# Kernel tuning notes

Hardware: AMD Instinct MI355X
Metric: run time of the kernel (lower is better)

The kernel has to match this reference:

```python
import math
import jax, jax.numpy as jnp
from jax import lax
import numpy as np

D_MODEL = 1024
BATCH = 8
SEQ = 2048
DEPTH = 1

PLE_DIM = 256
Q_BLOCK = 128

NSA_HEADS = 8
NSA_GROUPS = 2
NSA_HPG = NSA_HEADS // NSA_GROUPS
HEAD_DIM = 64
CMP_BLOCK = 32
CMP_STRIDE = 16
CMP_HIDDEN = 256
SEL_BLOCK = 64
SEL_TOPK = 8
WINDOW = 512
SEL_FORCE = 1.0e4

DIFF_HEADS = 4
DIFF_DH = 64
DIFF_VDIM = 2 * DIFF_DH

PEER_HEADS = 8
PEER_NKEYS = 128
PEER_NEXPERTS = PEER_NKEYS * PEER_NKEYS
PEER_DKEY = 256
PEER_TOPK = 16
PEER_CHUNK = 128

NSA_WIDTH = NSA_HEADS * HEAD_DIM
NSA_KV = NSA_GROUPS * HEAD_DIM
DIFF_QK = DIFF_HEADS * DIFF_DH
DIFF_WIDTH = DIFF_HEADS * DIFF_VDIM
IN_SPLITS = (NSA_WIDTH, 6 * NSA_KV, 3 * NSA_HEADS, 2 * DIFF_QK, 2 * DIFF_QK, DIFF_WIDTH, D_MODEL, D_MODEL)
IN_COLS = NSA_WIDTH + 6 * NSA_KV + 3 * NSA_HEADS + 4 * DIFF_QK + DIFF_WIDTH + 2 * D_MODEL

DEEPNORM_ALPHA = (2.0 * DEPTH) ** 0.25
DEEPNORM_BETA = (8.0 * DEPTH) ** -0.25
NEG = -1.0e30


def alibi_slopes(n):
    return jnp.exp2(-8.0 * jnp.arange(1, n + 1, dtype=jnp.float32) / n)


def layer_norm(x, g, b, eps=1e-5):
    xf = x.astype(jnp.float32)
    mu = jnp.mean(xf, axis=-1, keepdims=True)
    var = jnp.mean(jnp.square(xf - mu), axis=-1, keepdims=True)
    return ((xf - mu) * lax.rsqrt(var + eps) * g.astype(jnp.float32) + b.astype(jnp.float32)).astype(x.dtype)


def masked_softmax(s, mask):
    s = jnp.where(mask, s, NEG)
    m = jnp.max(s, axis=-1, keepdims=True)
    e = jnp.where(mask, jnp.exp(s - m), 0.0)
    return e / jnp.maximum(jnp.sum(e, axis=-1, keepdims=True), 1e-30)


def compress_kv(kv, pos_emb, w1, w2):
    S = kv.shape[2]
    nc = (S - CMP_BLOCK) // CMP_STRIDE + 1
    idx = jnp.arange(nc)[:, None] * CMP_STRIDE + jnp.arange(CMP_BLOCK)[None, :]
    blocks = kv[:, :, idx] + pos_emb
    flat = blocks.reshape(blocks.shape[:3] + (CMP_BLOCK * HEAD_DIM,))
    return jax.nn.gelu(flat @ w1, approximate=False) @ w2


def cmp_to_sel_weights(nc, n_sel):
    c0 = jnp.arange(nc)[:, None] * CMP_STRIDE
    s0 = jnp.arange(n_sel)[None, :] * SEL_BLOCK
    ov = jnp.minimum(c0 + CMP_BLOCK, s0 + SEL_BLOCK) - jnp.maximum(c0, s0)
    return jnp.clip(ov, 0, None).astype(jnp.float32) / CMP_BLOCK


def token_mixers(h, w_in, cmp_pos_k, cmp_pos_v, cmp_k_w1, cmp_k_w2, cmp_v_w1, cmp_v_w2,
                 lam_q1, lam_k1, lam_q2, lam_k2, diff_norm_g, w_branch_nsa, w_branch_diff, w_out, layer_idx):
    B, S, _ = h.shape
    dt = h.dtype
    f32 = jnp.float32
    nq = S // Q_BLOCK
    proj = h @ w_in
    cuts = np.cumsum(IN_SPLITS)[:-1].tolist()
    q_n, kv_n, g_n, q_d, k_d, v_d, gate_a, gate_b = jnp.split(proj, cuts, axis=-1)

    q_n = q_n.reshape(B, S, NSA_GROUPS, NSA_HPG, HEAD_DIM).transpose(0, 2, 3, 1, 4) * (HEAD_DIM ** -0.5)
    kv_n = kv_n.reshape(B, S, 6, NSA_GROUPS, HEAD_DIM).transpose(2, 0, 3, 1, 4)
    k_c, v_c, k_s, v_s, k_w, v_w = [kv_n[j] for j in range(6)]
    kc = compress_kv(k_c, cmp_pos_k, cmp_k_w1, cmp_k_w2)
    vc = compress_kv(v_c, cmp_pos_v, cmp_v_w1, cmp_v_w2)
    nc = kc.shape[2]
    c_end = jnp.arange(nc) * CMP_STRIDE + (CMP_BLOCK - 1)
    n_sel = S // SEL_BLOCK
    k_sel = min(SEL_TOPK, n_sel)
    sel_w = cmp_to_sel_weights(nc, n_sel)
    ks_blk = k_s.reshape(B, NSA_GROUPS, n_sel, SEL_BLOCK, HEAD_DIM)
    vs_blk = v_s.reshape(B, NSA_GROUPS, n_sel, SEL_BLOCK, HEAD_DIM)
    kw_pad = jnp.pad(k_w, ((0, 0), (0, 0), (WINDOW, 0), (0, 0)))
    vw_pad = jnp.pad(v_w, ((0, 0), (0, 0), (WINDOW, 0), (0, 0)))
    gates_n = jax.nn.sigmoid(g_n.reshape(B, nq, Q_BLOCK, NSA_GROUPS, NSA_HPG, 3)).transpose(1, 0, 3, 4, 2, 5)
    slopes_n = alibi_slopes(NSA_HEADS).reshape(NSA_GROUPS, NSA_HPG)[None, :, :, None, None]
    q_n_blk = jnp.moveaxis(q_n.reshape(B, NSA_GROUPS, NSA_HPG, nq, Q_BLOCK, HEAD_DIM), 3, 0)
    bi = jnp.arange(B)[:, None, None, None]
    gi = jnp.arange(NSA_GROUPS)[None, :, None, None]

    q_d = q_d.reshape(B, S, 2, DIFF_HEADS, DIFF_DH) * (DIFF_DH ** -0.5)
    k_d = k_d.reshape(B, S, 2, DIFF_HEADS, DIFF_DH)
    q1_blk = jnp.moveaxis(q_d[:, :, 0].transpose(0, 2, 1, 3).reshape(B, DIFF_HEADS, nq, Q_BLOCK, DIFF_DH), 2, 0)
    q2_blk = jnp.moveaxis(q_d[:, :, 1].transpose(0, 2, 1, 3).reshape(B, DIFF_HEADS, nq, Q_BLOCK, DIFF_DH), 2, 0)
    k1 = k_d[:, :, 0].transpose(0, 2, 1, 3)
    k2 = k_d[:, :, 1].transpose(0, 2, 1, 3)
    v_d = v_d.reshape(B, S, DIFF_HEADS, DIFF_VDIM).transpose(0, 2, 1, 3)
    lam_init = 0.8 - 0.6 * math.exp(-0.3 * layer_idx)
    lam = (jnp.exp(jnp.sum(lam_q1.astype(f32) * lam_k1.astype(f32)))
           - jnp.exp(jnp.sum(lam_q2.astype(f32) * lam_k2.astype(f32))) + lam_init)
    slopes_d = alibi_slopes(DIFF_HEADS)[None, :, None, None]
    key_pos = jnp.arange(S)
    norm_g = diff_norm_g.astype(f32)

    def block(args):
        i, qn, gn, qa, qb = args
        t = i * Q_BLOCK + jnp.arange(Q_BLOCK)
        dist_c = (t[:, None] - c_end[None, :]).astype(f32)
        s = jnp.einsum('bghqd,bgcd->bghqc', qn, kc).astype(f32) - slopes_n * dist_c
        p_cmp = masked_softmax(s, dist_c >= 0)
        o_cmp = jnp.einsum('bghqc,bgcd->bghqd', p_cmp.astype(dt), vc)
        imp = jnp.einsum('bghqc,cj->bgqj', p_cmp, sel_w)
        jb = jnp.arange(n_sel)[None, :]
        cur = (t // SEL_BLOCK)[:, None]
        allowed = jb * SEL_BLOCK <= t[:, None]
        forced = (jb == 0) | (jb == cur) | (jb == cur - 1)
        score = jnp.where(forced, SEL_FORCE, jnp.where(allowed, imp, -SEL_FORCE))
        _, sel = lax.top_k(score, k_sel)
        L = k_sel * SEL_BLOCK
        ks = ks_blk[bi, gi, sel].reshape(B, NSA_GROUPS, Q_BLOCK, L, HEAD_DIM)
        vs = vs_blk[bi, gi, sel].reshape(B, NSA_GROUPS, Q_BLOCK, L, HEAD_DIM)
        pos = (sel[..., None] * SEL_BLOCK + jnp.arange(SEL_BLOCK)).reshape(B, NSA_GROUPS, Q_BLOCK, L)
        dist_s = (t[None, None, :, None] - pos).astype(f32)[:, :, None]
        s = jnp.einsum('bghqd,bgqld->bghql', qn, ks).astype(f32) - slopes_n * dist_s
        o_slc = jnp.einsum('bghql,bgqld->bghqd', masked_softmax(s, dist_s >= 0).astype(dt), vs)
        kw = lax.dynamic_slice_in_dim(kw_pad, i * Q_BLOCK, WINDOW + Q_BLOCK, axis=2)
        vw = lax.dynamic_slice_in_dim(vw_pad, i * Q_BLOCK, WINDOW + Q_BLOCK, axis=2)
        wpos = i * Q_BLOCK - WINDOW + jnp.arange(WINDOW + Q_BLOCK)
        dist_w = t[:, None] - wpos[None, :]
        mask_w = (dist_w >= 0) & (dist_w < WINDOW) & (wpos[None, :] >= 0)
        s = jnp.einsum('bghqd,bgld->bghql', qn, kw).astype(f32) - slopes_n * dist_w.astype(f32)
        o_win = jnp.einsum('bghql,bgld->bghqd', masked_softmax(s, mask_w).astype(dt), vw)
        o_nsa = gn[..., 0:1] * o_cmp + gn[..., 1:2] * o_slc + gn[..., 2:3] * o_win
        o_nsa = o_nsa.transpose(0, 3, 1, 2, 4).reshape(B, Q_BLOCK, NSA_WIDTH)
        dist_d = (t[:, None] - key_pos[None, :]).astype(f32)
        mask_d = dist_d >= 0
        bias = -slopes_d * dist_d
        a1 = masked_softmax(jnp.einsum('bhqd,bhkd->bhqk', qa, k1).astype(f32) + bias, mask_d)
        a2 = masked_softmax(jnp.einsum('bhqd,bhkd->bhqk', qb, k2).astype(f32) + bias, mask_d)
        o = jnp.einsum('bhqk,bhkv->bhqv', (a1 - lam * a2).astype(dt), v_d).astype(f32)
        o = o * lax.rsqrt(jnp.mean(o * o, axis=-1, keepdims=True) + 1e-5) * norm_g * (1.0 - lam_init)
        o_diff = o.astype(dt).transpose(0, 2, 1, 3).reshape(B, Q_BLOCK, DIFF_WIDTH)
        return o_nsa, o_diff

    o_nsa, o_diff = lax.map(block, (jnp.arange(nq), q_n_blk, gates_n, q1_blk, q2_blk))
    o_nsa = jnp.moveaxis(o_nsa, 0, 1).reshape(B, S, NSA_WIDTH)
    o_diff = jnp.moveaxis(o_diff, 0, 1).reshape(B, S, DIFF_WIDTH)
    merged = (jax.nn.sigmoid(gate_a) * (o_nsa @ w_branch_nsa)
              + jax.nn.sigmoid(gate_b) * (o_diff @ w_branch_diff))
    return merged @ w_out


def peer_ffn(h, wq, subkeys1, subkeys2, u_tab, v_tab):
    B, S, D = h.shape
    f32 = jnp.float32
    q = (h @ wq).reshape(B, S, PEER_HEADS, 2, PEER_DKEY // 2)
    s1 = jnp.einsum('bshc,kc->bshk', q[:, :, :, 0], subkeys1).astype(f32)
    s2 = jnp.einsum('bshc,kc->bshk', q[:, :, :, 1], subkeys2).astype(f32)
    v1, i1 = lax.top_k(s1, PEER_TOPK)
    v2, i2 = lax.top_k(s2, PEER_TOPK)
    cand = (v1[..., :, None] + v2[..., None, :]).reshape(B, S, PEER_HEADS, PEER_TOPK * PEER_TOPK)
    cid = (i1[..., :, None] * PEER_NKEYS + i2[..., None, :]).reshape(B, S, PEER_HEADS, PEER_TOPK * PEER_TOPK)
    sc, pick = lax.top_k(cand, PEER_TOPK)
    eid = jnp.take_along_axis(cid, pick, axis=-1)
    g = jax.nn.softmax(sc, axis=-1).astype(h.dtype)
    n_chunk = (B * S) // PEER_CHUNK
    xs = h.reshape(n_chunk, PEER_CHUNK, D)
    es = eid.reshape(n_chunk, PEER_CHUNK, PEER_HEADS, PEER_TOPK)
    gs = g.reshape(n_chunk, PEER_CHUNK, PEER_HEADS, PEER_TOPK)

    def chunk(args):
        xc, ec, gc = args
        u = u_tab[ec]
        v = v_tab[ec]
        a = jax.nn.gelu(jnp.einsum('cd,chkd->chk', xc, u), approximate=False)
        return jnp.einsum('chk,chkd->cd', gc * a, v)

    return lax.map(chunk, (xs, es, gs)).reshape(B, S, D)


def setup_inputs(seed: int = 0) -> dict:
    key = jax.random.key(seed)
    ks = jax.random.split(key, 32)
    f32 = jnp.float32
    L = DEPTH

# ... rest of the reference not shown
```

## Files before the change

### kernel.hip

```cpp
#include <hip/hip_runtime.h>
#include <hip/hip_cooperative_groups.h>
#include <cstdio>
#include <cstring>
namespace cg = cooperative_groups;

#ifndef PHASE_MASK
#define PHASE_MASK 0x7ff
#endif
#ifndef REPEAT_MASK
#define REPEAT_MASK 0
#endif
#ifndef PROBE_SEL
#define PROBE_SEL 3
#endif
#ifndef EXTRA_SYNCS
#define EXTRA_SYNCS 0
#endif
#ifndef MULTI_LAUNCH
#define MULTI_LAUNCH 0
#endif

#define DI __device__ __forceinline__
typedef short bf16x8 __attribute__((ext_vector_type(8)));
typedef short s16x4 __attribute__((ext_vector_type(4)));
// ... 506 lines not shown
    const bf16_t* vbase = vT + ((size_t)(b * 768 + vrow + lr) * SEQ + lpart * 8);
    u32x4 rk, rv;
    int j = __builtin_ctz(tmask); tmask &= tmask - 1;
    rk = ldg16(kbase + (size_t)j * 64 * PJ); rv = ldg16(vbase + j * 64);
    __syncthreads();
    *(u32x4*)(sK + lr * 144 + lpart * 16) = rk; *(u32x4*)(sK + 9216 + lr * 144 + lpart * 16) = rv;
    __syncthreads();
    int st = 0;
#pragma unroll 1
    while (true) {
      const bool more = (tmask != 0u);
      int jn = 0;
      if (more) { jn = __builtin_ctz(tmask); tmask &= tmask - 1; rk = ldg16(kbase + (size_t)jn * 64 * PJ); rv = ldg16(vbase + jn * 64); }
      const unsigned char* cK = sK + st * 18432;
      f32x16 sc2[2];
      qk64(sc2, cK, 144, q, l32, h);
      const bool sel = (br == 0) ? (((mask >> j) & 1u) != 0u) : true;
      const int tw0 = qb * 64 + qt * 32;
      const bool fast = (br == 0) ? (j < cur && __builtin_amdgcn_ballot_w64(!sel) == 0ull)
                                  : (j * 64 + 63 <= tw0 && j * 64 >= tw0 + 31 - 511);
      softmax64<2>(sc2, m, l, o, t, j * 64, slope2, !fast, sel, hi, h);
      pv64<2>(o, sc2, cK + 9216, 144, 0, l32, h);
      if (!more) break;
      unsigned char* nK = sK + (st ^ 1) * 18432;
      *(u32x4*)(nK + lr * 144 + lpart * 16) = rk; *(u32x4*)(nK + 9216 + lr * 144 + lpart * 16) = rv;
      __syncthreads();
      st ^= 1; j = jn;
    }
    l += __shfl_xor(l, 32);
    const float scl = (br == 0 ? g1 : g2) / fmaxf(l, 1.0e-30f);
    comb[0] += o[0] * scl; comb[1] += o[1] * scl;
  }
  bf16_t* on = (bf16_t*)(P.ws + R_ONSA) + token * 512 + head * 64;
#pragma unroll
  for (int dvt = 0; dvt < 2; ++dvt)
#pragma unroll
    for (int gq = 0; gq < 4; ++gq) {
      u32x2 v = {pack2(comb[dvt][4 * gq], comb[dvt][4 * gq + 1]), pack2(comb[dvt][4 * gq + 2], comb[dvt][4 * gq + 3])};
      *(u32x2*)(on + dvt * 32 + 8 * gq + 4 * h) = v;
    }
}

DI void diff_item(const Params& P, int item, unsigned char* smem) {
  const int tid = threadIdx.x, lane = tid & 63, w = __builtin_amdgcn_readfirstlane(tid >> 6), l32 = lane & 31, h = lane >> 5;
  const int qb = item & 15, bh = item >> 4, b = bh >> 2, head = bh & 3;
  const int map = w >> 2, qt = w & 3;
  const int t = qb * 128 + qt * 32 + l32;
  const size_t token = (size_t)b * SEQ + t;
  const float slope2 = exp2f(-2.f * (float)(head + 1)) * 1.44269504f;
  const bf16_t* proj = (const bf16_t*)(P.ws + R_PROJ);
  const bf16_t* vT = (const bf16_t*)(P.ws + R_VT);
  unsigned char* sK1 = smem; unsigned char* sK2 = smem + 9216; unsigned char* sV = smem + 18432;
  bf16x8 q[4];
#pragma unroll
  for (int ks = 0; ks < 4; ++ks) q[ks] = *(const bf16x8*)(proj + token * PJ + 1024 + map * 256 + head * 64 + ks * 16 + h * 8);
  float m = MINIT, l = 0.f;
  f32x16 o[4];
#pragma unroll
  for (int d = 0; d < 4; ++d) o[d] = zero16();
  const int tmax_w = qb * 128 + qt * 32 + 31;
  const int lr = tid >> 3, lpart = tid & 7;
  const bf16_t* kbase = proj + ((size_t)b * SEQ + lr) * PJ + 1536 + head * 64 + lpart * 8;
  const bf16_t* vbase0 = vT + ((size_t)(b * 768 + 256 + head * 128 + lr) * SEQ + lpart * 8);
  const bf16_t* vbase1 = vbase0 + (size_t)64 * SEQ;
  const int nj = 2 * qb + 2;
#pragma unroll 1
  for (int j = 0; j < nj; ++j) {
    __syncthreads();
    {
      const size_t ko = (size_t)j * 64 * PJ; const int vo = j * 64;
      const u32x4 rk1 = ldg16(kbase + ko), rk2 = ldg16(kbase + ko + 256), rv0 = ldg16(vbase0 + vo), rv1 = ldg16(vbase1 + vo);
      *(u32x4*)(sK1 + lr * 144 + lpart * 16) = rk1; *(u32x4*)(sK2 + lr * 144 + lpart * 16) = rk2;
      *(u32x4*)(sV + lr * 144 + lpart * 16) = rv0; *(u32x4*)(sV + (64 + lr) * 144 + lpart * 16) = rv1;
    }
    __syncthreads();
    if (j * 64 <= tmax_w) {
      f32x16 sc2[2];
      qk64(sc2, map ? sK2 : sK1, 144, q, l32, h);
      softmax64<4>(sc2, m, l, o, t, j * 64, slope2, !(j * 64 + 63 <= tmax_w - 31), true, 0x7fffffff, h);
      pv64<4>(o, sc2, sV, 144, 0, l32, h);
    }
  }
  l += __shfl_xor(l, 32);
  const float inv = 1.f / fmaxf(l, 1.0e-30f);
  __syncthreads();
  float* ex = (float*)smem;
  if (map == 1) {
#pragma unroll
    for (int d = 0; d < 4; ++d)
#pragma unroll
      for (int i = 0; i < 16; ++i) ex[(qt * 64 + d * 16 + i) * 64 + lane] = o[d][i] * inv;
  }
  __syncthreads();
  if (map == 0) {
    const float lam = __uint_as_float(__hip_atomic_load((const unsigned*)(P.ws + SM_LAM), __ATOMIC_RELAXED, __HIP_MEMORY_SCOPE_AGENT));
    float ss = 0.f;
#pragma unroll
    for (int d = 0; d < 4; ++d)
#pragma unroll
      for (int i = 0; i < 16; ++i) {
        const float v = o[d][i] * inv - lam * ex[(qt * 64 + d * 16 + i) * 64 + lane];
        o[d][i] = v; ss += v * v;
      }
    ss += __shfl_xor(ss, 32);
    const float r = rsqrtf(ss * (1.f / 128.f) + 1.0e-5f) * 0.8f;
    const float* ng = P.in[13];
    bf16_t* od = (bf16_t*)(P.ws + R_ODIFF) + token * 512 + head * 128;
#pragma unroll
    for (int d = 0; d < 4; ++d)
#pragma unroll
      for (int gq = 0; gq < 4; ++gq) {
        const int dv = d * 32 + 8 * gq + 4 * h;
        const f32x4 gg = *(const f32x4*)(ng + dv);
        u32x2 v = {pack2(o[d][4 * gq] * r * gg[0], o[d][4 * gq + 1] * r * gg[1]), pack2(o[d][4 * gq + 2] * r * gg[2], o[d][4 * gq + 3] * r * gg[3])};
        *(u32x2*)(od + dv) = v;
      }
  }
}

DI void fp8_conv_item(const Params& P, int item);
#ifndef ATTN_SEL
#define ATTN_SEL 3
#endif
DI void phase_queue(const Params& P, unsigned char* smem, unsigned* qctr, const bool dyn) {
  const int ng = (P.ntiles_t - P.ntiles_early + 7) >> 3;
  const int nm = 512 + ng;
  const int total = 32 + 512 + nm;
  volatile int* sidx = (volatile int*)(smem + LDS_GEMM + 32);
  int idx = blockIdx.x;
  while (true) {
    if (dyn) {
      __syncthreads();
      if (threadIdx.x == 0) *sidx = (int)__hip_atomic_fetch_add(qctr, 1u, __ATOMIC_RELAXED, __HIP_MEMORY_SCOPE_AGENT);
      __syncthreads();
      idx = *sidx;
    }
    if (idx >= total) break;
    if (idx < 32) cmp1_tile(P, idx, smem);
    else {
      const int j = idx - 32;
      int kind, it;
      if (j < 1024) { kind = j & 1; it = j >> 1; } else { kind = 1; it = j - 512; }
      if (kind == 0) {
        if (ATTN_SEL & 1) { const int bh = it & 31, qb = 15 - (it >> 5); diff_item(P, bh * 16 + qb, smem); }
      } else if (it < 512) fp8_conv_item(P, it);
      else {
        const int t0 = P.ntiles_early + (it - 512) * 8;
        for (int tt = t0; tt < min(t0 + 8, P.ntiles_t); ++tt) transpose_tile(P, tt, smem);
      }
    }
    if (!dyn) idx += gridDim.x;
  }
}
DI void phase_nsa(const Params& P, unsigned char* smem) {
  if (ATTN_SEL & 2) {
#pragma unroll 1
    for (int i2 = blockIdx.x; i2 < 512; i2 += gridDim.x) {
      const int bg = i2 & 15, qb = (i2 < 256) ? 31 - (i2 >> 4) : (i2 >> 4) - 16;
      nsa_item(P, bg * 32 + qb, smem);
    }
  }
}

DI void phase_merge(const Params& P, unsigned char* smem) {
  const bf16_t* xb = (const bf16_t*)(P.ws + WS_XB);
  const bf16_t* wg = (const bf16_t*)(P.ws + WS_WGATE);
  const bf16_t* wbn = (const bf16_t*)(P.ws + WS_WBN);
  const bf16_t* wbd = (const bf16_t*)(P.ws + WS_WBD);
  const bf16_t* onsa = (const bf16_t*)(P.ws + R_ONSA);
  const bf16_t* odiff = (const bf16_t*)(P.ws + R_ODIFF);
  bf16_t* merged = (bf16_t*)(P.ws + R_MERGED);
#pragma unroll 1
  for (int tile = blockIdx.x; tile < 64 * 8; tile += gridDim.x) {
    const int mt = tile >> 3, nt = tile & 7, m0 = mt * 256, n0 = nt * 128;
    unsigned resp[2][2][8];
    unsigned gp[2][2][8];
    f32x16 va[2][2];
#pragma unroll
    for (int br = 0; br < 2; ++br) {
      zero_acc(va);
      const bf16_t* wgb = wg + (size_t)br * 1024 * DM;
      gemm_kloop<2, 2, false>(va, 16,
        [&](int r, int ko, int kt) { return ldg16(xb + (size_t)(m0 + r) * DM + kt * 64 + ko); },
        [&](int r, int ko, int kt) { return ldg16(wgb + (size_t)(n0 + r) * DM + kt * 64 + ko); }, smem);
#pragma unroll
      for (int tm = 0; tm < 2; ++tm)
#pragma unroll
        for (int tn = 0; tn < 2; ++tn)
#pragma unroll
          for (int i = 0; i < 8; ++i) gp[tm][tn][i] = pack2(sigmoidf_(va[tm][tn][2 * i]), sigmoidf_(va[tm][tn][2 * i + 1]));
      zero_acc(va);
      const bf16_t* oa = br ? odiff : onsa; const bf16_t* wb = br ? wbd : wbn;
      gemm_kloop<2, 2, false>(va, 8,
        [&](int r, int ko, int kt) { return ldg16(oa + (size_t)(m0 + r) * 512 + kt * 64 + ko); },
        [&](int r, int ko, int kt) { return ldg16(wb + (size_t)(n0 + r) * 512 + kt * 64 + ko); }, smem);
#pragma unroll
      for (int tm = 0; tm < 2; ++tm)
#pragma unroll
        for (int tn = 0; tn < 2; ++tn)
#pragma unroll
          for (int i = 0; i < 8; ++i) {
            const float p0 = bflo(gp[tm][tn][i]) * va[tm][tn][2 * i], p1 = bfhi(gp[tm][tn][i]) * va[tm][tn][2 * i + 1];
            if (br == 0) resp[tm][tn][i] = pack2(p0, p1);
            else { va[tm][tn][2 * i] = bflo(resp[tm][tn][i]) + p0; va[tm][tn][2 * i + 1] = bfhi(resp[tm][tn][i]) + p1; }
          }
    }
    gemm_epi_rows<2, 2>(va, smem, [&](int m, int n, f32x4 v) {
      u32x2 o = {pack2(v[0], v[1]), pack2(v[2], v[3])};
      *(u32x2*)(merged + (size_t)(m0 + m) * DM + n0 + n) = o;
    });
  }
}
DI void phase_outproj(const Params& P, unsigned char* smem) {
  const bf16_t* merged = (const bf16_t*)(P.ws + R_MERGED);
  const bf16_t* wo = (const bf16_t*)(P.ws + WS_WOUT);
  const float* x = P.in[0];
  for (int tile = blockIdx.x; tile < 64 * 8; tile += gridDim.x) {
    const int mt = tile >> 3, nt = tile & 7, m0 = mt * 256, n0 = nt * 128;
    f32x16 acc[2][2]; zero_acc(acc);
    gemm_kloop<2, 2>(acc, 16,
      [&](int r, int ko, int kt) { return ldg16(merged + (size_t)(m0 + r) * DM + kt * 64 + ko); },
      [&](int r, int ko, int kt) { return ldg16(wo + (size_t)(n0 + r) * DM + kt * 64 + ko); }, smem);
    gemm_epi_rows<2, 2>(acc, smem, [&](int m, int n, f32x4 v) {
      const size_t o = (size_t)(m0 + m) * DM + n0 + n;
      const f32x4 xv = *(const f32x4*)(x + o);
      *(f32x4*)(P.out + o) = xv * LN_ALPHA + v;
    });
  }
}
DI float wave_sum(float v) {
#pragma unroll
  for (int off = 32; off >= 1; off >>= 1) v += __shfl_xor(v, off);
  return v;
}
DI void phase_ln1(const Params& P) {
  const int tid = threadIdx.x, lane = tid & 63, w = tid >> 6;
  const float* gam = P.in[17]; const float* bet = P.in[18];
  bf16_t* hb = (bf16_t*)(P.ws + WS_XB);
  for (int row = blockIdx.x * 8 + w; row < T; row += gridDim.x * 8) {
    const float* r = P.out + (size_t)row * DM;
    float* wr_ = P.out + (size_t)row * DM;
    f32x4 v[4];
    v[0] = *(const f32x4*)(r + lane * 8); v[1] = *(const f32x4*)(r + lane * 8 + 4); v[2] = *(const f32x4*)(r + 512 + lane * 8); v[3] = *(const f32x4*)(r + 512 + lane * 8 + 4);
    float s = 0.f;
#pragma unroll
    for (int i = 0; i < 4; ++i) s += v[i][0] + v[i][1] + v[i][2] + v[i][3];
    const float mu = wave_sum(s) * (1.f / 1024.f);
    float ss = 0.f;
#pragma unroll
    for (int i = 0; i < 4; ++i)
#pragma unroll
      for (int k = 0; k < 4; ++k) { const float d = v[i][k] - mu; ss += d * d; }
    const float rs = rsqrtf(wave_sum(ss) * (1.f / 1024.f) + 1.0e-5f);
#pragma unroll
    for (int i = 0; i < 4; ++i) {
      const int c = (i >> 1) * 512 + lane * 8 + (i & 1) * 4;
      const f32x4 gg = *(const f32x4*)(gam + c), bb = *(const f32x4*)(bet + c);
#pragma unroll
      for (int k = 0; k < 4; ++k) v[i][k] = (v[i][k] - mu) * rs * gg[k] + bb[k];
      *(f32x4*)(wr_ + c) = v[i];
    }
    *(u32x4*)(hb + (size_t)row * DM + lane * 8) = cvt8(v[0], v[1]);
    *(u32x4*)(hb + (size_t)row * DM + 512 + lane * 8) = cvt8(v[2], v[3]);
  }
}

DI void fp8_conv_item(const Params& P, int item) {
  const int tid = threadIdx.x, lane = tid & 63, w = tid >> 6;
  for (int rr_ = 0; rr_ < 8; ++rr_) {
    const int row = item * 64 + w * 8 + rr_;
    const int which = row >> 14, rr = row & 16383;
    const float* sp = P.in[22 + which] + (size_t)rr * DM + lane * 16;
    f32x4 a[4];
#pragma unroll
    for (int i = 0; i < 4; ++i) a[i] = *(const f32x4*)(sp + i * 4);
    float mx = 0.f;
#pragma unroll
    for (int i = 0; i < 4; ++i)
#pragma unroll
      for (int k = 0; k < 4; ++k) mx = fmaxf(mx, fabsf(a[i][k]));
#pragma unroll
    for (int off = 32; off >= 1; off >>= 1) mx = fmaxf(mx, __shfl_xor(mx, off));
    const float sc = mx > 0.f ? 256.f / mx : 1.f;
    u32x4 o;
#pragma unroll
    for (int i = 0; i < 4; ++i) {
      int wd = 0;
      wd = __builtin_amdgcn_cvt_pk_fp8_f32(a[i][0] * sc, a[i][1] * sc, wd, false);
      wd = __builtin_amdgcn_cvt_pk_fp8_f32(a[i][2] * sc, a[i][3] * sc, wd, true);
      o[i] = (unsigned)wd;
    }
    *(u32x4*)(P.ws + (which ? R_VB8 : R_UB8) + (size_t)rr * 1024 + lane * 16) = o;
    if (lane == 0) ((float*)(P.ws + R_USC))[row] = mx > 0.f ? mx * (1.f / 256.f) : 1.f;
  }
}

DI void bubble16(float (&tv)[16], float v) {
#pragma unroll
  for (int k = 0; k < 16; ++k) { const float hi = fmaxf(tv[k], v); v = fminf(tv[k], v); tv[k] = hi; }
}
DI void ce_desc(float& a, float& b) { const float hi = fmaxf(a, b), lo = fminf(a, b); a = hi; b = lo; }
DI void bitonic_merge16_desc(float (&v)[16]) {
#pragma unroll
  for (int j = 8; j > 0; j >>= 1)
#pragma unroll
    for (int i = 0; i < 16; ++i) { const int l = i ^ j; if (l > i) ce_desc(v[i], v[l]); }
}
DI void sort16_desc(float (&v)[16]) {
#pragma unroll
  for (int k = 2; k <= 16; k <<= 1)
#pragma unroll
    for (int j = k >> 1; j > 0; j >>= 1)
#pragma unroll
      for (int i = 0; i < 16; ++i) { const int l = i ^ j; if (l > i) { if ((i & k) == 0) ce_desc(v[i], v[l]); else ce_desc(v[l], v[i]); } }
}
DI void merge_top16(float (&tv)[16], const float (&nv)[16]) {
#pragma unroll
  for (int i = 0; i < 16; ++i) tv[i] = fmaxf(tv[i], nv[15 - i]);
  bitonic_merge16_desc(tv);
}
DI void phase_route(const Params& P, unsigned char* smem) {
  const int tid = threadIdx.x, lane = tid & 63, w = tid >> 6, l32 = lane & 31, h = lane >> 5;
  const bf16_t* hb = (const bf16_t*)(P.ws + WS_XB);
  const bf16_t* wq = (const bf16_t*)(P.ws + WS_WQ);
  u32x2* rec = (u32x2*)(P.ws + R_EID);
  unsigned char* idxb = smem + 110592 + tid * 32;
  for (int tile = blockIdx.x; tile < 64 * 8; tile += gridDim.x) {
    const int mt = tile >> 3, hd = tile & 7, m0 = mt * 256;
    float top[2][16];
#pragma unroll
    for (int half = 0; half < 2; ++half) {
      const int n0 = hd * 256 + half * 128;
      f32x16 acc[2][2]; zero_acc(acc);
      gemm_kloop<2, 2>(acc, 16,
        [&](int r, int ko, int kt) { return ldg16(hb + (size_t)(m0 + r) * DM + kt * 64 + ko); },
        [&](int r, int ko, int kt) { return ldg16(wq + (size_t)(n0 + r) * DM + kt * 64 + ko); }, smem);
      gemm_epi<2, 2>(acc, [&](int m, int n, float v0, float v1, float v2, float v3) {
        bf16_t* d = (bf16_t*)smem + m * 136 + n;
        d[0] = f2bf(v0); d[136] = f2bf(v1); d[272] = f2bf(v2); d[408] = f2bf(v3);
      });
      {
        const bf16_t* sk = (const bf16_t*)(P.ws + (half ? SM_SK2 : SM_SK1));
#pragma unroll
        for (int i = 0; i < 4; ++i) {
          const int c = tid + i * NTHR;
          *(u32x4*)(smem + 69632 + (c >> 4) * 272 + (c & 15) * 16) = ldg16(sk + (c >> 4) * 128 + (c & 15) * 8);
        }
      }
      __syncthreads();
      float tv[16];
#pragma unroll
      for (int k = 0; k < 16; ++k) tv[k] = -3.0e38f;
#pragma unroll 1
      for (int ktp = 0; ktp < 2; ++ktp) {
        f32x16 st[2]; st[0] = zero16(); st[1] = zero16();
#pragma unroll 2
        for (int ks = 0; ks < 8; ++ks) {
          const bf16x8 qf = *(const bf16x8*)(smem + (w * 32 + l32) * 272 + (ks * 2 + h) * 16);
#pragma unroll
          for (int kk = 0; kk < 2; ++kk) {
            const bf16x8 a = *(const bf16x8*)(smem + 69632 + ((ktp * 2 + kk) * 32 + l32) * 272 + (ks * 2 + h) * 16);
            st[kk] = MFMA(a, qf, st[kk]);
          }
        }
#pragma unroll
        for (int kk = 0; kk < 2; ++kk) {
          float gsort[16];
#pragma unroll
          for (int i = 0; i < 16; ++i) {
            const unsigned key = (unsigned)((ktp * 2 + kk) * 32 + crow(i, h));
            gsort[i] = __uint_as_float((__float_as_uint(st[kk][i]) & ~127u) | key);
          }
          sort16_desc(gsort);
          merge_top16(tv, gsort);
        }
      }
      float pv[16];
#pragma unroll
      for (int k = 0; k < 16; ++k) pv[k] = __shfl_xor(tv[k], 32);
      merge_top16(tv, pv);
#pragma unroll
      for (int k = 0; k < 16; ++k) top[half][k] = tv[k];
    }
#pragma unroll
    for (int k = 0; k < 16; ++k) { idxb[k] = (unsigned char)(__float_as_uint(top[0][k]) & 127u); idxb[16 + k] = (unsigned char)(__float_as_uint(top[1][k]) & 127u); }
    float tv[16];
#pragma unroll
    for (int k = 0; k < 16; ++k) tv[k] = -3.0e38f;
#pragma unroll
    for (int a = 0; a < 16; ++a)
#pragma unroll
      for (int bb = 0; bb < 16; ++bb)
        if ((a + 1) * (bb + 1) <= 16) {
          const float sum = __uint_as_float(__float_as_uint(top[0][a]) & ~127u) + __uint_as_float(__float_as_uint(top[1][bb]) & ~127u);
          bubble16(tv, __uint_as_float((__float_as_uint(sum) & ~255u) | (unsigned)(a * 16 + bb)));
        }
    float e[16], es = 0.f;
    const float mx = __uint_as_float(__float_as_uint(tv[0]) & ~255u);
#pragma unroll
    for (int k = 0; k < 16; ++k) { e[k] = __expf(__uint_as_float(__float_as_uint(tv[k]) & ~255u) - mx); es += e[k]; }
    const float inv = 1.f / es;
    if (h == 0) {
      const size_t base = ((size_t)(m0 + w * 32 + l32) * 8 + hd) * 16;
#pragma unroll
      for (int k = 0; k < 16; ++k) {
        const unsigned code = __float_as_uint(tv[k]) & 255u;
        u32x2 rc = {(unsigned)idxb[code >> 4] * 128u + (unsigned)idxb[16 + (code & 15)], __float_as_uint(e[k] * inv)};
        rec[base + k] = rc;
      }
    }
    __syncthreads();
  }
}

template <int TK>
DI void gather_batch(const unsigned char* ub, const unsigned char* vb, const float* usc, const float* vsc, const u32x2* srt,
                     int base, int n, const f32x2 (&x)[8], f32x2 (&acc)[8], int lane, int sub, bool b5, bool b4, bool b3) {
#pragma unroll 1
  for (int i = 0; i < n; i += 8) {
    const bool valid = (i + sub) < n;
    const u32x2 rc = srt[base + (valid ? i + sub : i)];
    const int my_e = (int)rc[0];
    const float gate = valid ? __uint_as_float(rc[1]) : 0.f;
    u32x4 ur[8], vr[8];
#pragma unroll
    for (int e = 0; e < 8; ++e) {
      const int id = __builtin_amdgcn_readlane(my_e, 8 * e);
      ur[e] = *(const u32x4*)(ub + (size_t)id * 1024 + lane * 16);
    }
#pragma unroll
    for (int e = 0; e < 8; ++e) {
      const int id = __builtin_amdgcn_readlane(my_e, 8 * e);
      vr[e] = *(const u32x4*)(vb + (size_t)id * 1024 + lane * 16);
    }
    const float su = usc[my_e], sv = vsc[my_e];
    float d[8];
#pragma unroll
    for (int e = 0; e < 8; ++e) {
      f32x2 sacc = f32x2{0.f, 0.f};
#pragma unroll
      for (int k = 0; k < 4; ++k) {
        sacc = __builtin_elementwise_fma(__builtin_amdgcn_cvt_pk_f32_fp8((int)ur[e][k], false), x[2 * k], sacc);
        sacc = __builtin_elementwise_fma(__builtin_amdgcn_cvt_pk_f32_fp8((int)ur[e][k], true), x[2 * k + 1], sacc);
      }
      d[e] = sacc[0] + sacc[1];
    }
    float r4[4], r2[2];
#pragma unroll
    for (int k = 0; k < 4; ++k) { const float keep = b5 ? d[k + 4] : d[k], send = b5 ? d[k] : d[k + 4]; r4[k] = keep + __shfl_xor(send, 32); }
#pragma unroll
    for (int k = 0; k < 2; ++k) { const float keep = b4 ? r4[k + 2] : r4[k], send = b4 ? r4[k] : r4[k + 2]; r2[k] = keep + __shfl_xor(send, 16); }
    float r1;
    { const float keep = b3 ? r2[1] : r2[0], send = b3 ? r2[0] : r2[1]; r1 = keep + __shfl_xor(send, 8); }
    r1 += __shfl_xor(r1, 4); r1 += __shfl_xor(r1, 2); r1 += __shfl_xor(r1, 1);
    const float wv = gate * geluf_(r1 * su) * sv;
#pragma unroll
    for (int e = 0; e < 8; ++e) {
      const float wt = __builtin_bit_cast(float, __builtin_amdgcn_readlane(__builtin_bit_cast(int, wv), 8 * e));
      const f32x2 w2 = f32x2{wt, wt};
#pragma unroll
      for (int k = 0; k < 4; ++k) {
        acc[2 * k] = __builtin_elementwise_fma(__builtin_amdgcn_cvt_pk_f32_fp8((int)vr[e][k], false), w2, acc[2 * k]);
        acc[2 * k + 1] = __builtin_elementwise_fma(__builtin_amdgcn_cvt_pk_f32_fp8((int)vr[e][k], true), w2, acc[2 * k + 1]);
      }
    }
  }
}
DI void phase_gather(const Params& P, unsigned char* smem) {
  const int tid = threadIdx.x, lane = tid & 63, w = __builtin_amdgcn_readfirstlane(tid >> 6);
  const unsigned char* ub = P.ws + R_UB8;
  const unsigned char* vb = P.ws + R_VB8;
  const float* usc = (const float*)(P.ws + R_USC);
  const float* vsc = (const float*)(P.ws + R_VSC);
  const float* gam = P.in[24]; const float* bet = P.in[25];
  bf16_t* hb = (bf16_t*)(P.ws + WS_XB);
  const int sub = (lane >> 3) & 7;
  const bool b5 = (lane & 32) != 0, b4 = (lane & 16) != 0, b3 = (lane & 8) != 0;
  unsigned char* wbase = smem + w * 5120;
  u32x2* srt = (u32x2*)wbase;
  int* cnt = (int*)(wbase + 4096);
  int* off = (int*)(wbase + 4096 + 256);
  int* cur = (int*)(wbase + 4096 + 512);
  __syncthreads();
  for (int grp = blockIdx.x * 8 + w; grp < T / 4; grp += gridDim.x * 8) {
    const int tok0 = grp * 4;
    f32x2 x[4][8], acc[4][8];
#pragma unroll
    for (int tk = 0; tk < 4; ++tk) {
      const u32x2* rec = (const u32x2*)(P.ws + R_EID) + (size_t)(tok0 + tk) * 128;
      const u32x2 r0 = rec[lane], r1 = rec[64 + lane];
      if (lane < 16) cnt[tk * 16 + lane] = 0;
      const int c0 = (int)(r0[0] >> 11), c1 = (int)(r1[0] >> 11);
      atomicAdd(&cnt[tk * 16 + c0], 1); atomicAdd(&cnt[tk * 16 + c1], 1);
      if (lane < 16) {
        int sacc = 0;
        for (int j = 0; j < 16; ++j) sacc += (j < lane) ? cnt[tk * 16 + j] : 0;
        off[tk * 16 + lane] = sacc; cur[tk * 16 + lane] = sacc;
      }
      const int p0 = atomicAdd(&cur[tk * 16 + c0], 1);
      srt[tk * 128 + p0] = r0;
      const int p1 = atomicAdd(&cur[tk * 16 + c1], 1);
      srt[tk * 128 + p1] = r1;
      const float* rin = P.out + (size_t)(tok0 + tk) * DM + lane * 16;
#pragma unroll
      for (int i = 0; i < 4; ++i) { const f32x4 a = *(const f32x4*)(rin + i * 4); x[tk][2 * i] = f32x2{a[0], a[1]}; x[tk][2 * i + 1] = f32x2{a[2], a[3]}; }
#pragma unroll
      for (int k = 0; k < 8; ++k) acc[tk][k] = f32x2{0.f, 0.f};
    }
    __builtin_amdgcn_s_waitcnt(0xc07f);
#pragma unroll 1
    for (int c = 0; c < 8; ++c) {
#pragma unroll
      for (int tk = 0; tk < 4; ++tk) {
        const int n = __builtin_amdgcn_readfirstlane(cnt[tk * 16 + c]);
        const int base = __builtin_amdgcn_readfirstlane(off[tk * 16 + c]);
        gather_batch<0>(ub, vb, usc, vsc, srt + tk * 128, base, n, x[tk], acc[tk], lane, sub, b5, b4, b3);
      }
    }
#pragma unroll
    for (int tk = 0; tk < 4; ++tk) {
      float* r = P.out + (size_t)(tok0 + tk) * DM + lane * 16;
      float y[16];
      float s = 0.f;
#pragma unroll
      for (int k = 0; k < 8; ++k) { y[2 * k] = acc[tk][k][0] + LN_ALPHA * x[tk][k][0]; y[2 * k + 1] = acc[tk][k][1] + LN_ALPHA * x[tk][k][1]; s += y[2 * k] + y[2 * k + 1]; }
      const float mu = wave_sum(s) * (1.f / 1024.f);
      float ss = 0.f;
#pragma unroll
      for (int k = 0; k < 16; ++k) { const float dd = y[k] - mu; ss += dd * dd; }
      const float rs = rsqrtf(wave_sum(ss) * (1.f / 1024.f) + 1.0e-5f);
      f32x4 o[4];
#pragma unroll
      for (int i = 0; i < 4; ++i) {
        const int cc = lane * 16 + i * 4;
        const f32x4 gg = *(const f32x4*)(gam + cc), bb = *(const f32x4*)(bet + cc);
#pragma unroll
        for (int k = 0; k < 4; ++k) o[i][k] = (y[i * 4 + k] - mu) * rs * gg[k] + bb[k];
        *(f32x4*)(r + i * 4) = o[i];
      }
      *(u32x4*)(hb + (size_t)(tok0 + tk) * DM + lane * 16) = cvt8(o[0], o[1]);
      *(u32x4*)(hb + (size_t)(tok0 + tk) * DM + lane * 16 + 8) = cvt8(o[2], o[3]);
    }
  }
}

DI void phase_final(const Params& P, unsigned char* smem, const bool dry) {
  const bf16_t* hb = (const bf16_t*)(P.ws + WS_XB);
  const bf16_t* wpg = (const bf16_t*)(P.ws + WS_WPG);
  const bf16_t* wpp = (const bf16_t*)(P.ws + WS_WPP);
  const float* pp = P.in[1];
  for (int tile = blockIdx.x; tile < 64 * 8; tile += gridDim.x) {
    const int mt = tile >> 3, nt = tile & 7, m0 = mt * 256, n0 = nt * 128;
    f32x16 ag[2][2], ap[2][2]; zero_acc(ag); zero_acc(ap);
    gemm_kloop<2, 2>(ag, 16,
      [&](int r, int ko, int kt) { return ldg16(hb + (size_t)(m0 + r) * DM + kt * 64 + ko); },
      [&](int r, int ko, int kt) { return ldg16(wpg + (size_t)(n0 + r) * DM + kt * 64 + ko); }, smem);
    gemm_kloop<2, 2>(ap, 4,
      [&](int r, int ko, int kt) { const float* s = pp + (size_t)(m0 + r) * 256 + kt * 64 + ko; return cvt8(*(const f32x4*)s, *(const f32x4*)(s + 4)); },
      [&](int r, int ko, int kt) { return ldg16(wpp + (size_t)(n0 + r) * 256 + kt * 64 + ko); }, smem);
#pragma unroll
    for (int tm = 0; tm < 2; ++tm)
#pragma unroll
      for (int tn = 0; tn < 2; ++tn)
#pragma unroll
        for (int i = 0; i < 16; ++i) ag[tm][tn][i] = sigmoidf_(ag[tm][tn][i]) * ap[tm][tn][i];
    gemm_epi_rows<2, 2>(ag, smem, [&](int m, int n, f32x4 v) {
      const size_t o = (size_t)(m0 + m) * DM + n0 + n;
      const f32x4 hv = *(const f32x4*)(P.out + o);
      float* dst = dry ? (float*)(P.ws + WS_R + 32 * MiB) : P.out;
      *(f32x4*)(dst + o) = hv + v;
    });
  }
}

#define XB_TMO      128
#define XB_XCNT(j)  (256  + 64 * (j))
#define XB_XSUB(j)  (1280 + 64 * (j))
#define XB_XGEN(j)  (2304 + 64 * (j))
#define XB_TOP      3328
#define XB_TOPGEN   3392
#define XCD_BAR_WORDS 3456
#define XB_SPIN_CAP (1u << 18)
#define LAS __attribute__((address_space(3)))

__device__ __forceinline__ unsigned xb_ld(unsigned* p)              { return __hip_atomic_load(p, __ATOMIC_RELAXED, __HIP_MEMORY_SCOPE_AGENT); }
__device__ __forceinline__ unsigned xb_add(unsigned* p, unsigned v) { return __hip_atomic_fetch_add(p, v, __ATOMIC_RELAXED, __HIP_MEMORY_SCOPE_AGENT); }
__device__ __forceinline__ unsigned xb_xcc_id() { return (unsigned)__builtin_amdgcn_s_getreg((3 << 11) | 20) & 0xFu; }
#define XB_SPIN(cond, bar) do { unsigned _sp = 0; while (cond) { __builtin_amdgcn_s_sleep(1); \
    if ((++_sp & 255u) == 0u) { if (xb_ld(&(bar)[XB_TMO])) break; if (_sp > XB_SPIN_CAP) { atomicAdd(&(bar)[XB_TMO], 1u); break; } } } } while (0)

struct XcdBarrier {
    unsigned* bar; unsigned x;
    volatile LAS unsigned* st;
};

__device__ __forceinline__ XcdBarrier xcd_barrier_post(unsigned* bar, volatile LAS unsigned* st) {
    XcdBarrier b; b.bar = bar; b.x = xb_xcc_id(); b.st = st;
    if (threadIdx.x == 0) (void)xb_add(&bar[XB_XCNT(b.x)], 1u);
    return b;
}
__device__ __forceinline__ void xcd_barrier_complete(unsigned* bar, unsigned x, unsigned& nloc, unsigned& nx) {
    const unsigned G = gridDim.x * gridDim.y * gridDim.z;
    unsigned sum, cnt, mine, sp = 0u;
    for (;;) {
        sum = 0u; cnt = 0u; mine = 0u;
#pragma unroll
        for (unsigned j = 0; j < 16; ++j) { const unsigned c = xb_ld(&bar[XB_XCNT(j)]); sum += c; cnt += (c > 0u) ? 1u : 0u; mine = (j == x) ? c : mine; }
        if (sum == G) break;
        __builtin_amdgcn_s_sleep(1);
        if ((++sp & 255u) == 0u) { if (xb_ld(&bar[XB_TMO])) break; if (sp > XB_SPIN_CAP) { atomicAdd(&bar[XB_TMO], 1u); break; } }
    }
    nloc = mine > 0u ? mine : 1u; nx = cnt > 0u ? cnt : 1u;
}

__device__ __forceinline__ void xcd_barrier(const XcdBarrier& b) {
    asm volatile("s_waitcnt vmcnt(0)" ::: "memory");
    __syncthreads();
    if (threadIdx.x == 0) {
        unsigned* bar = b.bar;
        __builtin_amdgcn_s_waitcnt(0);
        unsigned nloc = b.st[0], nx = b.st[1];
        if (nloc == 0u) { xcd_barrier_complete(bar, b.x, nloc, nx); b.st[0] = nloc; b.st[1] = nx; }
        const unsigned old = xb_add(&bar[XB_XSUB(b.x)], 1u);
        const unsigned gen = old / nloc;
        if (old + 1u == (gen + 1u) * nloc) {
            __builtin_amdgcn_fence(__ATOMIC_RELEASE, "agent");
            asm volatile("s_waitcnt vmcnt(0)" ::: "memory");
            const unsigned og = xb_add(&bar[XB_TOP], 1u);
            const unsigned tg = og / nx;
            if (og + 1u == (tg + 1u) * nx) xb_add(&bar[XB_TOPGEN], 1u);
            else XB_SPIN(xb_ld(&bar[XB_TOPGEN]) == tg, bar);
            __builtin_amdgcn_fence(__ATOMIC_ACQUIRE, "agent");
            xb_add(&bar[XB_XGEN(b.x)], 1u);
            asm volatile("s_waitcnt vmcnt(0)" ::: "memory");
        } else {
            XB_SPIN(xb_ld(&bar[XB_XGEN(b.x)]) == gen, bar);
            __builtin_amdgcn_fence(__ATOMIC_ACQUIRE, "agent");
            asm volatile("s_waitcnt vmcnt(0)" ::: "memory");
        }
    }
    __syncthreads();
}


DI void grid_barrier(unsigned* ctr, unsigned target) {
  asm volatile("s_waitcnt vmcnt(0)" ::: "memory");
  __syncthreads();
  if (threadIdx.x == 0) {
    __builtin_amdgcn_fence(__ATOMIC_RELEASE, "agent");
    asm volatile("s_waitcnt vmcnt(0)" ::: "memory");
    __hip_atomic_fetch_add(ctr, 1u, __ATOMIC_RELAXED, __HIP_MEMORY_SCOPE_AGENT);
    unsigned sp = 0;
    while (__hip_atomic_load(ctr, __ATOMIC_RELAXED, __HIP_MEMORY_SCOPE_AGENT) < target) {
      __builtin_amdgcn_s_sleep(1);
      if (++sp > (1u << 24)) break;
    }
    __builtin_amdgcn_fence(__ATOMIC_ACQUIRE, "agent");
    asm volatile("s_waitcnt vmcnt(0)" ::: "memory");
  }
  __syncthreads();
}

__global__ void __launch_bounds__(NTHR) mk_fwd(Params P) {
  extern __shared__ __attribute__((aligned(16))) unsigned char smem[];
  cg::grid_group grid = cg::this_grid();
  unsigned* bar_ctr = (unsigned*)(P.ws + SM_BAR);
  if (P.ph_lo > 1000) grid.sync();
  XcdBarrier xb;
  {
    volatile LAS unsigned* stw = (volatile LAS unsigned*)(smem + LDS_GEMM);
    if (threadIdx.x == 0) { stw[0] = 0u; stw[1] = 0u; stw[2] = 0u; stw[3] = 0u; }
    __syncthreads();
    if (P.ph_hi - P.ph_lo > 1) xb = xcd_barrier_post(bar_ctr, stw);
    else { xb.bar = bar_ctr; xb.x = 0; xb.st = stw; }
  }
  if ((PHASE_MASK & (1 << 0)) && P.ph_lo <= 0 && 0 < P.ph_hi) {
    if (P.ph_lo < 0) xcd_barrier(xb);
    for (int rep = 0; rep < (((REPEAT_MASK >> 0) & 1) ? 2 : 1); ++rep) phase_prep(P, smem);
    asm volatile("" ::: "memory");
  }
  if ((PHASE_MASK & (1 << 1)) && P.ph_lo <= 1 && 1 < P.ph_hi) {
    if (P.ph_lo < 1) xcd_barrier(xb);
    for (int rep = 0; rep < (((REPEAT_MASK >> 1) & 1) ? 2 : 1); ++rep) phase_inproj(P, smem);
    asm volatile("" ::: "memory");
  }
  if ((PHASE_MASK & (1 << 2)) && P.ph_lo <= 2 && 2 < P.ph_hi) {
    if (P.ph_lo < 2) xcd_barrier(xb);
    phase_queue(P, smem, bar_ctr + 8, (P.ph_hi - P.ph_lo) > 1);
    asm volatile("" ::: "memory");
  }
  if ((PHASE_MASK & (1 << 3)) && P.ph_lo <= 3 && 3 < P.ph_hi) {
    if (P.ph_lo < 3) xcd_barrier(xb);
    for (int rep = 0; rep < (((REPEAT_MASK >> 3) & 1) ? 2 : 1); ++rep) phase_cmp2(P, smem);
    asm volatile("" ::: "memory");
  }
  if ((PHASE_MASK & (1 << 4)) && P.ph_lo <= 4 && 4 < P.ph_hi) {
    if (P.ph_lo < 4) xcd_barrier(xb);
    for (int rep = 0; rep < (((REPEAT_MASK >> 4) & 1) ? 2 : 1); ++rep) phase_nsa(P, smem);
    asm volatile("" ::: "memory");
  }
  if ((PHASE_MASK & (1 << 5)) && P.ph_lo <= 5 && 5 < P.ph_hi) {
    if (P.ph_lo < 5) xcd_barrier(xb);
    for (int rep = 0; rep < (((REPEAT_MASK >> 5) & 1) ? 2 : 1); ++rep) phase_merge(P, smem);
    asm volatile("" ::: "memory");
  }
  if ((PHASE_MASK & (1 << 6)) && P.ph_lo <= 6 && 6 < P.ph_hi) {
    if (P.ph_lo < 6) xcd_barrier(xb);
    for (int rep = 0; rep < (((REPEAT_MASK >> 6) & 1) ? 2 : 1); ++rep) phase_outproj(P, smem);
    asm volatile("" ::: "memory");
  }
  if ((PHASE_MASK & (1 << 7)) && P.ph_lo <= 7 && 7 < P.ph_hi) {
    if (P.ph_lo < 7) xcd_barrier(xb);
    for (int rep = 0; rep < (((REPEAT_MASK >> 7) & 1) ? 2 : 1); ++rep) phase_ln1(P);
    asm volatile("" ::: "memory");
  }
  if ((PHASE_MASK & (1 << 8)) && P.ph_lo <= 8 && 8 < P.ph_hi) {
    if (P.ph_lo < 8) xcd_barrier(xb);
    for (int rep = 0; rep < (((REPEAT_MASK >> 8) & 1) ? 2 : 1); ++rep) phase_route(P, smem);
    asm volatile("" ::: "memory");
  }
  if ((PHASE_MASK & (1 << 9)) && P.ph_lo <= 9 && 9 < P.ph_hi) {
    if (P.ph_lo < 9) xcd_barrier(xb);
    for (int rep = 0; rep < (((REPEAT_MASK >> 9) & 1) ? 2 : 1); ++rep) phase_gather(P, smem);
    asm volatile("" ::: "memory");
  }
  if ((PHASE_MASK & (1 << 10)) && P.ph_lo <= 10 && 10 < P.ph_hi) {
    if (P.ph_lo < 10) xcd_barrier(xb);
    for (int rep = 0; rep < (((REPEAT_MASK >> 10) & 1) ? 2 : 1); ++rep) phase_final(P, smem, (((REPEAT_MASK >> 10) & 1) != 0) && rep == 0);
    for (int xs = 0; xs < EXTRA_SYNCS; ++xs) xcd_barrier(xb);
    asm volatile("" ::: "memory");
  }
}

static void add_job(Params& p, const float* src, size_t dst_off, int ld, int col0, int ncols, int npad, int K) {
  TJob& j = p.jobs[p.njobs++];
  j.src = src; j.dst = (bf16_t*)(p.ws + dst_off); j.ld = ld; j.col0 = col0; j.ncols = ncols; j.npad = npad; j.K = K; j.tile0 = p.ntiles_t;
  p.ntiles_t += (npad / 64) * (K / 64);
}

extern "C" void kernel_launch(void* const* d_in, const int* in_sizes, int n_in, void* d_out, int out_size, void* d_ws, size_t ws_size, hipStream_t stream) {
  static int grid = 0;
  if (grid == 0) {
    int dev = 0, cus = 0, per_cu = 0;
    hipGetDevice(&dev);
    hipDeviceGetAttribute(&cus, hipDeviceAttributeMultiprocessorCount, dev);
    hipFuncSetAttribute((const void*)mk_fwd, hipFuncAttributeMaxDynamicSharedMemorySize, LDS_BYTES);
    hipOccupancyMaxActiveBlocksPerMultiprocessor(&per_cu, (const void*)mk_fwd, NTHR, LDS_BYTES);
    if (per_cu < 1) { fprintf(stderr, "occupancy query returned %d\n", per_cu); per_cu = 1; }
    grid = cus * per_cu;
    (void)hipGetLastError();
  }
  Params p;
  memset(&p, 0, sizeof(p));
  for (int i = 0; i < 28; ++i) p.in[i] = (const float*)d_in[i];
  p.out = (float*)d_out; p.ws = (unsigned char*)d_ws;
  const float* w_in = p.in[2];
  const size_t e2 = 2;
  add_job(p, w_in, WS_WINR + e2 * 0 * 1024, 4888, 0, 512, 512, 1024);
  add_job(p, w_in, WS_WINR + e2 * 512 * 1024, 4888, 512, 128, 128, 1024);
  add_job(p, w_in, WS_WINR + e2 * 640 * 1024, 4888, 768, 128, 128, 1024);
  add_job(p, w_in, WS_WINR + e2 * 768 * 1024, 4888, 1024, 128, 128, 1024);
  add_job(p, w_in, WS_WINR + e2 * 896 * 1024, 4888, 640, 128, 128, 1024);
  add_job(p, w_in, WS_WINR + e2 * 1024 * 1024, 4888, 1304, 512, 512, 1024);
  add_job(p, w_in, WS_WINR + e2 * 1536 * 1024, 4888, 1816, 512, 512, 1024);
  add_job(p, w_in, WS_WINR + e2 * 2048 * 1024, 4888, 1280, 24, 128, 1024);
  add_job(p, w_in, WS_WINR + e2 * 2176 * 1024, 4888, 896, 128, 128, 1024);
  add_job(p, w_in, WS_WINR + e2 * 2304 * 1024, 4888, 1152, 128, 128, 1024);
  add_job(p, w_in, WS_WINR + e2 * 2432 * 1024, 4888, 2328, 512, 512, 1024);
  add_job(p, p.in[5], WS_CW1K, 256, 0, 256, 256, 2048);
  add_job(p, p.in[7], WS_CW1V, 256, 0, 256, 256, 2048);
  add_job(p, p.in[6], SM_CW2K, 64, 0, 64, 64, 256);
  add_job(p, p.in[8], SM_CW2V, 64, 0, 64, 64, 256);
  p.ntiles_early = p.ntiles_t;
  add_job(p, w_in, WS_WGATE, 4888, 2840, 2048, 2048, 1024);
  add_job(p, p.in[14], WS_WBN, 1024, 0, 1024, 1024, 512);
  add_job(p, p.in[15], WS_WBD, 1024, 0, 1024, 1024, 512);
  add_job(p, p.in[16], WS_WOUT, 1024, 0, 1024, 1024, 1024);
  add_job(p, p.in[19], WS_WQ, 2048, 0, 2048, 2048, 1024);
  add_job(p, p.in[27], WS_WPG, 1024, 0, 1024, 1024, 1024);
  add_job(p, p.in[26], WS_WPP, 1024, 0, 1024, 1024, 256);
#if MULTI_LAUNCH
  for (int ph = 0; ph < NPHASE; ++ph) {
    p.ph_lo = ph; p.ph_hi = ph + 1;
    hipLaunchKernelGGL(mk_fwd, dim3(grid), dim3(NTHR), LDS_BYTES, stream, p);
  }
#else
  p.ph_lo = 0; p.ph_hi = NPHASE;
  (void)hipMemsetAsync((char*)d_ws + SM_BAR, 0, XCD_BAR_WORDS * 4, stream);
  void* args[] = {&p};
  hipError_t e = hipLaunchCooperativeKernel((const void*)mk_fwd, dim3(grid), dim3(NTHR), args, LDS_BYTES, stream);
  if (e != hipSuccess) fprintf(stderr, "cooperative launch failed: %s (grid %d)\n", hipGetErrorString(e), grid);
#endif
}
```

Measured before the change: 1.348 ms.

## Dynamic work queue for NSA phase and recompute LN1 in PEER instead of storing

The NSA attention phase switches from static strided item assignment to an atomic work-counter queue, ordering items heaviest-first (late query blocks first) to balance the causal load across blocks. The LN1 phase no longer writes normalized fp32 rows back to the output buffer. Instead the PEER phase reloads the pre-norm rows and recomputes the LayerNorm in registers, removing one full fp32 write. The cost is an extra atomic and two block barriers per NSA item, plus duplicated LN arithmetic. Any later phase that reads the normalized fp32 residual from the output buffer (for example the second residual add) may now see un-normalized data.

New measurement: 1.334 ms. No clear change (-1.0%).

```diff
diff --git a/kernel.hip b/kernel.hip
--- a/kernel.hip
+++ b/kernel.hip
@@ -682,13 +682,21 @@
     if (!dyn) idx += gridDim.x;
   }
 }
-DI void phase_nsa(const Params& P, unsigned char* smem) {
-  if (ATTN_SEL & 2) {
-#pragma unroll 1
-    for (int i2 = blockIdx.x; i2 < 512; i2 += gridDim.x) {
-      const int bg = i2 & 15, qb = (i2 < 256) ? 31 - (i2 >> 4) : (i2 >> 4) - 16;
-      nsa_item(P, bg * 32 + qb, smem);
-    }
+DI void phase_nsa(const Params& P, unsigned char* smem, unsigned* qctr, const bool dyn) {
+  volatile int* sidx = (volatile int*)(smem + LDS_GEMM + 32);
+  int idx = blockIdx.x;
+  if (!(ATTN_SEL & 2)) return;
+  while (true) {
+    if (dyn) {
+      __syncthreads();
+      if (threadIdx.x == 0) *sidx = (int)__hip_atomic_fetch_add(qctr, 1u, __ATOMIC_RELAXED, __HIP_MEMORY_SCOPE_AGENT);
+      __syncthreads();
+      idx = *sidx;
+    }
+    if (idx >= 512) break;
+    const int bg = idx & 15, qb = 31 - (idx >> 4);
+    nsa_item(P, bg * 32 + qb, smem);
+    if (!dyn) idx += gridDim.x;
   }
 }
 
@@ -769,7 +777,6 @@
   bf16_t* hb = (bf16_t*)(P.ws + WS_XB);
   for (int row = blockIdx.x * 8 + w; row < T; row += gridDim.x * 8) {
     const float* r = P.out + (size_t)row * DM;
-    float* wr_ = P.out + (size_t)row * DM;
     f32x4 v[4];
     v[0] = *(const f32x4*)(r + lane * 8); v[1] = *(const f32x4*)(r + lane * 8 + 4); v[2] = *(const f32x4*)(r + 512 + lane * 8); v[3] = *(const f32x4*)(r + 512 + lane * 8 + 4);
     float s = 0.f;
@@ -788,7 +795,6 @@
       const f32x4 gg = *(const f32x4*)(gam + c), bb = *(const f32x4*)(bet + c);
 #pragma unroll
       for (int k = 0; k < 4; ++k) v[i][k] = (v[i][k] - mu) * rs * gg[k] + bb[k];
-      *(f32x4*)(wr_ + c) = v[i];
     }
     *(u32x4*)(hb + (size_t)row * DM + lane * 8) = cvt8(v[0], v[1]);
     *(u32x4*)(hb + (size_t)row * DM + 512 + lane * 8) = cvt8(v[2], v[3]);
@@ -1032,8 +1038,28 @@
       const int p1 = atomicAdd(&cur[tk * 16 + c1], 1);
       srt[tk * 128 + p1] = r1;
       const float* rin = P.out + (size_t)(tok0 + tk) * DM + lane * 16;
-#pragma unroll
-      for (int i = 0; i < 4; ++i) { const f32x4 a = *(const f32x4*)(rin + i * 4); x[tk][2 * i] = f32x2{a[0], a[1]}; x[tk][2 * i + 1] = f32x2{a[2], a[3]}; }
+      {
+        f32x4 a[4];
+#pragma unroll
+        for (int i = 0; i < 4; ++i) a[i] = *(const f32x4*)(rin + i * 4);
+        float s1 = 0.f;
+#pragma unroll
+        for (int i = 0; i < 4; ++i) s1 += a[i][0] + a[i][1] + a[i][2] + a[i][3];
+        const float mu1 = wave_sum(s1) * (1.f / 1024.f);
+        float s2 = 0.f;
+#pragma unroll
+        for (int i = 0; i < 4; ++i)
+#pragma unroll
+          for (int k = 0; k < 4; ++k) { const float dd = a[i][k] - mu1; s2 += dd * dd; }
+        const float rs1 = rsqrtf(wave_sum(s2) * (1.f / 1024.f) + 1.0e-5f);
+#pragma unroll
+        for (int i = 0; i < 4; ++i) {
+          const f32x4 gg = *(const f32x4*)(P.in[17] + lane * 16 + i * 4), bb = *(const f32x4*)(P.in[18] + lane * 16 + i * 4);
+#pragma unroll
+          for (int k = 0; k < 4; ++k) a[i][k] = (a[i][k] - mu1) * rs1 * gg[k] + bb[k];
+          x[tk][2 * i] = f32x2{a[i][0], a[i][1]}; x[tk][2 * i + 1] = f32x2{a[i][2], a[i][3]};
+        }
+      }
 #pragma unroll
       for (int k = 0; k < 8; ++k) acc[tk][k] = f32x2{0.f, 0.f};
     }
@@ -1226,7 +1252,7 @@
   }
   if ((PHASE_MASK & (1 << 4)) && P.ph_lo <= 4 && 4 < P.ph_hi) {
     if (P.ph_lo < 4) xcd_barrier(xb);
-    for (int rep = 0; rep < (((REPEAT_MASK >> 4) & 1) ? 2 : 1); ++rep) phase_nsa(P, smem);
+    phase_nsa(P, smem, bar_ctr + 9, (P.ph_hi - P.ph_lo) > 1);
     asm volatile("" ::: "memory");
   }
   if ((PHASE_MASK & (1 << 5)) && P.ph_lo <= 5 && 5 < P.ph_hi) {
```
